# Performance work log

Hardware: AMD Instinct MI355X
Metric: run time of the kernel (lower is better)

The kernel has to match this reference:

```python
import math
import jax
import jax.numpy as jnp
from jax import lax

D_MODEL = 1024
BATCH = 16
SEQ = 256
DEPTH = 4
DEC_BATCH = 8
DEC_SEQ = 2048
PAST_LEN = 256

GRID_W = 64
N_MIXERS = 4
N_LAYERS_MLA = len(range(0, DEPTH, N_MIXERS))
N_LAYERS_DIFF = len(range(1, DEPTH, N_MIXERS))
N_LAYERS_SCONV = len(range(2, DEPTH, N_MIXERS))
N_LAYERS_GMLP = len(range(3, DEPTH, N_MIXERS))
EPS = 1e-6
ROPE_THETA = 10000.0
Q_BLOCK = 128
MLA_HEADS = 8
MLA_NOPE = 128
MLA_ROPE = 64
MLA_V = 128
MLA_Q_LORA = 768
MLA_KV_LORA = 256
DIFF_HEADS = 8
DIFF_HD = D_MODEL // (2 * DIFF_HEADS)
GMLP_WIDTH = D_MODEL
GMLP_CHUNK = 128
GMLP_GROUPS = 8
FFN_HIDDEN = 2816
N_MOD = 6


def _rms(x, g):
    xf = x.astype(jnp.float32)
    y = xf * lax.rsqrt(jnp.mean(xf * xf, axis=-1, keepdims=True) + EPS)
    return (y * g.astype(jnp.float32)).astype(x.dtype)


def _modulate(x, g, shift, scale):
    return _rms(x, g) * (1 + scale) + shift


def _axial_rope_tables(s, rope_dim):
    rows = s // GRID_W
    row = jnp.repeat(jnp.arange(rows, dtype=jnp.float32), GRID_W)
    col = jnp.tile(jnp.arange(GRID_W, dtype=jnp.float32), rows)
    n_freq = rope_dim // 4
    inv_freq = ROPE_THETA ** (-jnp.arange(n_freq, dtype=jnp.float32) / n_freq)
    ang = jnp.concatenate([row[:, None] * inv_freq, col[:, None] * inv_freq], axis=-1)
    return jnp.cos(ang), jnp.sin(ang)


def _rope(x, cos, sin):
    s, half = cos.shape
    bshape = (1, s) + (1,) * (x.ndim - 3) + (half,)
    cos = cos.reshape(bshape)
    sin = sin.reshape(bshape)
    xf = x.astype(jnp.float32)
    x1, x2 = xf[..., :half], xf[..., half:]
    return jnp.concatenate([x1 * cos - x2 * sin, x2 * cos + x1 * sin], axis=-1).astype(x.dtype)


def _dwconv3(x, w):
    xp = jnp.pad(x, ((0, 0), (1, 1), (0, 0)))
    return xp[:, :-2] * w[0] + xp[:, 1:-1] * w[1] + xp[:, 2:] * w[2]


def _attend(q, k, v):
    b, sq, g, h, d = q.shape
    nb = sq // Q_BLOCK
    scale = d ** -0.5
    qb = jnp.moveaxis(q.reshape(b, nb, Q_BLOCK, g, h, d), 1, 0)

    def block(qi):
        s = jnp.einsum('bqghd,bkghd->bghqk', qi, k).astype(jnp.float32) * scale
        p = jax.nn.softmax(s, axis=-1).astype(v.dtype)
        return jnp.einsum('bghqk,bkhe->bqghe', p, v)

    o = lax.map(block, qb)
    return jnp.moveaxis(o, 0, 1).reshape(b, sq, g, h, v.shape[-1])


def _mla(h, rope, ctx, w_down, q_norm, kv_norm, w_uq, w_uk, w_uv, qn_nope, qn_rope, kn_nope, kn_rope, w_o):
    b, s, _ = h.shape
    c_q, c_kv, k_rope = jnp.split(h @ w_down, [MLA_Q_LORA, MLA_Q_LORA + MLA_KV_LORA], axis=-1)
    q = (_rms(c_q, q_norm) @ w_uq).reshape(b, s, MLA_HEADS, MLA_NOPE + MLA_ROPE)
    q_nope = _rms(q[..., :MLA_NOPE], qn_nope)
    q_rope = _rms(q[..., MLA_NOPE:], qn_rope)
    c_kv = _rms(c_kv, kv_norm)
    k_rope = _rms(k_rope, kn_rope)
    if rope is None:
        ckv_all, kr_all = c_kv, k_rope
    else:
        q_rope = _rope(q_rope, *rope)
        ckv_all = jnp.concatenate([ctx[0], c_kv], axis=1)
        kr_all = jnp.concatenate([ctx[1], _rope(k_rope, *rope)], axis=1)
    l = ckv_all.shape[1]
    k_nope = _rms((ckv_all @ w_uk).reshape(b, l, MLA_HEADS, MLA_NOPE), kn_nope)
    k_pe = jnp.broadcast_to(kr_all[:, :, None, :], (b, l, MLA_HEADS, MLA_ROPE))
    k = jnp.concatenate([k_nope, k_pe], axis=-1)[:, :, None]
    v = (ckv_all @ w_uv).reshape(b, l, MLA_HEADS, MLA_V)
    qf = jnp.concatenate([q_nope, q_rope], axis=-1)[:, :, None]
    o = _attend(qf, k, v).reshape(b, s, MLA_HEADS * MLA_V)
    return o @ w_o, c_kv, k_rope


def _diff(h, rope, ctx, lam_init, w_qkv, qn, kn, lq1, lk1, lq2, lk2, head_norm, w_o):
    b, s, _ = h.shape
    q, k, v = jnp.split(h @ w_qkv, 3, axis=-1)
    q = _rms(q.reshape(b, s, 2, DIFF_HEADS, DIFF_HD), qn)
    k = _rms(k.reshape(b, s, 2, DIFF_HEADS, DIFF_HD), kn)
    v = v.reshape(b, s, DIFF_HEADS, 2 * DIFF_HD)
    if rope is None:
        k_all, v_all = k, v
    else:
        q = _rope(q, *rope)
        k_all = jnp.concatenate([ctx[0], _rope(k, *rope)], axis=1)
        v_all = jnp.concatenate([ctx[1], v], axis=1)
    o = _attend(q, k_all, v_all)
    lam = (jnp.exp(jnp.sum(lq1.astype(jnp.float32) * lk1.astype(jnp.float32)))
           - jnp.exp(jnp.sum(lq2.astype(jnp.float32) * lk2.astype(jnp.float32))) + lam_init).astype(o.dtype)
    o = o[:, :, 0] - lam * o[:, :, 1]
    o = _rms(o, head_norm) * (1.0 - lam_init)
    return o.reshape(b, s, D_MODEL) @ w_o, k, v


def _short_conv(h, w_in, conv_w, w_out):
    gb, gc, u = jnp.split(h @ w_in, 3, axis=-1)
    return (gb * _dwconv3(gc * u, conv_w)) @ w_out


def _chunk_gmlp(h, w_in, v_norm, w_s, b_s, w_out):
    b, s, _ = h.shape
    u, v = jnp.split(jax.nn.gelu(h @ w_in), 2, axis=-1)
    v = _rms(v, v_norm).reshape(b, s // GMLP_CHUNK, GMLP_CHUNK, GMLP_GROUPS, GMLP_WIDTH // GMLP_GROUPS)
    mixed = jnp.einsum('gpq,bcqge->bcpge', w_s, v) + b_s.T[None, None, :, :, None]
    return (u * mixed.reshape(b, s, GMLP_WIDTH)) @ w_out


def _conv_ffn(h, w_in, conv_w, conv_b, w_out):
    a = _dwconv3(h @ w_in, conv_w) + conv_b
    g, up = jnp.split(a, 2, axis=-1)
    return (jax.nn.silu(g) * up) @ w_out


def setup_inputs(seed: int = 0) -> dict:
    key = jax.random.key(seed)
    ks = iter(jax.random.split(key, 64))

    def nrm(shape, scale=1.0):
        return jax.random.normal(next(ks), shape, jnp.float32) * scale

    def gain(shape):
        return 1.0 + nrm(shape, 0.02)

    D = D_MODEL
    nA, nB, nC, nD = N_LAYERS_MLA, N_LAYERS_DIFF, N_LAYERS_SCONV, N_LAYERS_GMLP
    return {
        "x_prompt": nrm((BATCH, SEQ, D)),
        "x_sample": nrm((DEC_BATCH, DEC_SEQ, D)),
        "cache_mla_ckv": nrm((DEC_BATCH, nA, PAST_LEN, MLA_KV_LORA)),
        "cache_mla_krope": nrm((DEC_BATCH, nA, PAST_LEN, MLA_ROPE)),
        "cache_diff_k": nrm((DEC_BATCH, nB, PAST_LEN, 2, DIFF_HEADS, DIFF_HD)),
        "cache_diff_v": nrm((DEC_BATCH, nB, PAST_LEN, DIFF_HEADS, 2 * DIFF_HD)),
        "c": nrm((DEC_BATCH, D)),
        "c_ctx": nrm((D,)),
        "ada_w": nrm((DEPTH, D, N_MOD * D), 0.5 * D ** -0.5),
        "ada_b": nrm((DEPTH, N_MOD * D), 0.02),
        "norm1_g": gain((DEPTH, D)),
        "norm2_g": gain((DEPTH, D)),
        "mla_w_down": nrm((nA, D, MLA_Q_LORA + MLA_KV_LORA + MLA_ROPE), D ** -0.5),
        "mla_q_norm": gain((nA, MLA_Q_LORA)),
        "mla_kv_norm": gain((nA, MLA_KV_LORA)),
        "mla_w_uq": nrm((nA, MLA_Q_LORA, MLA_HEADS * (MLA_NOPE + MLA_ROPE)), MLA_Q_LORA ** -0.5),
        "mla_w_uk": nrm((nA, MLA_KV_LORA, MLA_HEADS * MLA_NOPE), MLA_KV_LORA ** -0.5),
        "mla_w_uv": nrm((nA, MLA_KV_LORA, MLA_HEADS * MLA_V), MLA_KV_LORA ** -0.5),
        "mla_qn_nope": gain((nA, MLA_NOPE)),
        "mla_qn_rope": gain((nA, MLA_ROPE)),
        "mla_kn_nope": gain((nA, MLA_NOPE)),
        "mla_kn_rope": gain((nA, MLA_ROPE)),
        "mla_w_o": nrm((nA, MLA_HEADS * MLA_V, D), (MLA_HEADS * MLA_V) ** -0.5),
        "diff_w_qkv": nrm((nB, D, 3 * D), D ** -0.5),
        "diff_qn": gain((nB, DIFF_HD)),
        "diff_kn": gain((nB, DIFF_HD)),
        "diff_lq1": nrm((nB, DIFF_HD), 0.1),
        "diff_lk1": nrm((nB, DIFF_HD), 0.1),
        "diff_lq2": nrm((nB, DIFF_HD), 0.1),
        "diff_lk2": nrm((nB, DIFF_HD), 0.1),
        "diff_head_norm": gain((nB, 2 * DIFF_HD)),
        "diff_w_o": nrm((nB, D, D), D ** -0.5),
        "sconv_w_in": nrm((nC, D, 3 * D), D ** -0.5),
        "sconv_w": nrm((nC, 3, D), 3 ** -0.5),
        "sconv_w_out": nrm((nC, D, D), D ** -0.5),
        "gmlp_w_in": nrm((nD, D, 2 * GMLP_WIDTH), D ** -0.5),
        "gmlp_v_norm": gain((nD, GMLP_WIDTH)),
        "gmlp_w_s": nrm((nD, GMLP_GROUPS, GMLP_CHUNK, GMLP_CHUNK), GMLP_CHUNK ** -0.5),
        "gmlp_b_s": 1.0 + nrm((nD, GMLP_GROUPS, GMLP_CHUNK), 0.01),
        "gmlp_w_out": nrm((nD, GMLP_WIDTH, D), GMLP_WIDTH ** -0.5),
        "ffn_w_in": nrm((DEPTH, D, 2 * FFN_HIDDEN), D ** -0.5),
        "ffn_conv_w": nrm((DEPTH, 3, 2 * FFN_HIDDEN), 3 ** -0.5),
        "ffn_conv_b": nrm((DEPTH, 2 * FFN_HIDDEN), 0.02),
        "ffn_w_out": nrm((DEPTH, FFN_HIDDEN, D), FFN_HIDDEN ** -0.5),
    }


def reference(x_prompt, x_sample, cache_mla_ckv, cache_mla_krope, cache_diff_k, cache_diff_v, c,
              c_ctx, ada_w, ada_b, norm1_g, norm2_g,
              mla_w_down, mla_q_norm, mla_kv_norm, mla_w_uq, mla_w_uk, mla_w_uv,
              mla_qn_nope, mla_qn_rope, mla_kn_nope, mla_kn_rope, mla_w_o,
              diff_w_qkv, diff_qn, diff_kn, diff_lq1, diff_lk1, diff_lq2, diff_lk2, diff_head_norm, diff_w_o,
              sconv_w_in, sconv_w, sconv_w_out,
              gmlp_w_in, gmlp_v_norm, gmlp_w_s, gmlp_b_s, gmlp_w_out,
              ffn_w_in, ffn_conv_w, ffn_conv_b, ffn_w_out):
    s_lat = x_sample.shape[1]
    rope_mla = _axial_rope_tables(s_lat, MLA_ROPE)
    rope_diff = _axial_rope_tables(s_lat, DIFF_HD)
    cond_ctx = jax.nn.silu(c_ctx)[None, :]
    cond_lat = jax.nn.silu(c)
    yp, ys = x_prompt, x_sample
    st_ckv, st_kr, st_dk, st_dv = [], [], [], []
    for i in range(DEPTH):
        kind, j = i % N_MIXERS, i // N_MIXERS
        mod_p = jnp.split((cond_ctx @ ada_w[i] + ada_b[i])[:, None, :], N_MOD, axis=-1)
        mod_s = jnp.split((cond_lat @ ada_w[i] + ada_b[i])[:, None, :], N_MOD, axis=-1)
        hp = _modulate(yp, norm1_g[i], mod_p[0], mod_p[1])
        hs = _modulate(ys, norm1_g[i], mod_s[0], mod_s[1])
        if kind == 0:
            prm = (mla_w_down[j], mla_q_norm[j], mla_kv_norm[j], mla_w_uq[j], mla_w_uk[j], mla_w_uv[j],
                   mla_qn_nope[j], mla_qn_rope[j], mla_kn_nope[j], mla_kn_rope[j], mla_w_o[j])
            mp, ckv_p, kr_p = _mla(hp, None, None, *prm)
            ms, _, _ = _mla(hs, rope_mla, (cache_mla_ckv[:, j], cache_mla_krope[:, j]), *prm)
            st_ckv.append(ckv_p)
            st_kr.append(kr_p)
        elif kind == 1:
            lam_init = 0.8 - 0.6 * math.exp(-0.3 * i)
            prm = (diff_w_qkv[j], diff_qn[j], diff_kn[j], diff_lq1[j], diff_lk1[j], diff_lq2[j], diff_lk2[j],
                   diff_head_norm[j], diff_w_o[j])
            mp, k_p, v_p = _diff(hp, None, None, lam_init, *prm)
            ms, _, _ = _diff(hs, rope_diff, (cache_diff_k[:, j], cache_diff_v[:, j]), lam_init, *prm)
            st_dk.append(k_p)
            st_dv.append(v_p)
        elif kind == 2:
            prm = (sconv_w_in[j], sconv_w[j], sconv_w_out[j])
# ... rest of the reference not shown
```

## Files before the change

### kernel.hip

```cpp
#include <hip/hip_runtime.h>
#include <hip/hip_cooperative_groups.h>
#include <cstdio>
namespace cg = cooperative_groups;

#define LAS __attribute__((address_space(3)))
typedef unsigned short bf16_t;
typedef short bf16x8 __attribute__((ext_vector_type(8)));
typedef float f32x4 __attribute__((ext_vector_type(4)));
typedef unsigned u32x4 __attribute__((ext_vector_type(4)));
typedef unsigned u32x2 __attribute__((ext_vector_type(2)));

#ifndef SYNC_MODE
#define SYNC_MODE 1
#endif

constexpr int T = 20480, TP = 4096, D = 1024, KVT = 22528, LLAT = 2304;
constexpr int NTHREADS = 512;
constexpr int LDS_BYTES = 131072 + 64;
constexpr float EPS = 1e-6f;
constexpr float LOG2E = 1.4426950408889634f;

constexpr size_t OW_DOWN = 0, OW_UQ = 1310720, OW_UKV = 2490368, OW_OMLA = 3014656, OW_QKV = 4063232, OW_ODIFF = 7208960,
                 OW_SIN = 8257536, OW_SOUT = 11403264, OW_GIN = 12451840, OW_GS = 14548992, OW_GOUT = 14680064, OW_FFN = 15728640,
                 FFN_STRIDE = 8650752, FIN_ELEMS = 5767168;
constexpr size_t WS_W = 0, WS_MOD = 100663296, WS_ROPE = 101548032, WS_H = 102072320, WS_AR = 148209664, WS_BAR = 372342784, WS_GST = WS_BAR + 16384, WS_END = WS_GST + 81920;
constexpr size_t A_CQ = 0, A_KVIN = 31457280, A_KR = 42991616, A_DN = 45875200, A_QH = 45875200, A_KH = A_QH + 62914560, A_VT = A_KH + 69206016;
constexpr size_t D_QH = 0, D_KH = 41943040, D_VT = 88080384, D_O2 = 134217728;
constexpr size_t F_ACT = 0, F_HALO = 115343360;
constexpr size_t O_CKV = 20971520, O_KR = 22020096, O_DK = 22282240, O_DV = 26476544;

struct Params { const float* in[44]; float* out; unsigned char* ws; };
typedef const __attribute__((address_space(4))) Params* KP;

__device__ __forceinline__ int tidx() { int t = (int)threadIdx.x; asm volatile("" : "+v"(t)); return t; }
__device__ __forceinline__ int bidx() { int b = (int)blockIdx.x; asm volatile("" : "+s"(b)); return b; }
__device__ __forceinline__ unsigned cvt_pk_bf16(float lo, float hi) { unsigned r; asm volatile("v_cvt_pk_bf16_f32 %0, %1, %2" : "=v"(r) : "v"(lo), "v"(hi)); return r; }
__device__ __forceinline__ unsigned cvt_pk_bf16_mf(float lo, float hi) { unsigned r; asm volatile("v_cvt_pk_bf16_f32 %0, %1, %2\n\ts_nop 1" : "=v"(r) : "v"(lo), "v"(hi)); return r; }
__device__ __forceinline__ bf16_t f2bf(float x) { return (bf16_t)(cvt_pk_bf16(x, 0.f) & 0xffffu); }
__device__ __forceinline__ float bf2f(unsigned b) { return __uint_as_float(b << 16); }
__device__ __forceinline__ float bflo(unsigned w) { return __uint_as_float(w << 16); }
__device__ __forceinline__ float bfhi(unsigned w) { return __uint_as_float(w & 0xffff0000u); }
__device__ __forceinline__ float wave_sum(float v) {
#pragma unroll
    for (int o = 32; o >= 1; o >>= 1) v += __shfl_xor(v, o);
    return v;
}
__device__ __forceinline__ float silu_f(float x) { return x * __builtin_amdgcn_rcpf(1.0f + __builtin_amdgcn_exp2f(-x * LOG2E)); }
__device__ __forceinline__ float gelu_tanh_f(float x) {
    const float z = 0.7978845608028654f * (x + 0.044715f * x * x * x);
    const float e = __builtin_amdgcn_exp2f(2.0f * LOG2E * z);
    const float th = 1.0f - 2.0f * __builtin_amdgcn_rcpf(e + 1.0f);
    return 0.5f * x * (1.0f + th);
}
__device__ __forceinline__ const float* xrow(const float* xp, const float* xs, int row) { return row < TP ? xp + (size_t)row * D : xs + (size_t)(row - TP) * D; }
__device__ __forceinline__ int kvrow_of(int row) { if (row < TP) return row; const int r = row - TP; return TP + (r >> 11) * LLAT + 256 + (r & 2047); }

namespace pg8 {
constexpr int BM = 256, BK = 64, HALF = 128, HTB = HALF * BK * 2, NXCD = 8, WGM = 8;
__device__ __forceinline__ int lds_byte(int r, int c) { const int st = (r >> 4) * 2 + (c >> 5), rr = r & 15, cc = c & 31, ob = rr * 64 + cc * 2; return st * 1024 + (ob ^ (((ob >> 9) & 1) << 5)); }
__device__ __forceinline__ void stage_rc(int b, int& R, int& C) { const int st = b / 1024, sb = b % 1024, swz = sb ^ (((sb >> 9) & 1) << 5); R = (st >> 1) * 16 + swz / 64; C = (st & 1) * 32 + (swz % 64) / 2; }
__device__ __forceinline__ int perm32(int rho) { const int n = rho >> 4, i = rho & 15; return 8 * (i >> 2) + 4 * n + (i & 3); }
struct Unit { int pm, pn; };
struct Gemm { const bf16_t* A; const bf16_t* Bt; int M, N, K; };
struct StaticOrder {
    int nM, nN, nwg, G, c;
    __device__ void init(int M, int N, int G_, int c_) { nM = M / BM; nN = N / BM; nwg = nM * nN; G = G_; c = c_; }
    __device__ bool next(int i, Unit& u) const {
        const long L = (long)i * G + c; if (L >= nwg) return false;
        int wgid = (int)L; { const int q = nwg / NXCD, r = nwg % NXCD, xcd = wgid % NXCD, off = wgid / NXCD; wgid = (xcd < r ? xcd * (q + 1) : r * (q + 1) + (xcd - r) * q) + off; }
        const int nig = WGM * nN, gid = wgid / nig, fm = gid * WGM, gsz = (nM - fm) < WGM ? (nM - fm) : WGM;
        u.pm = fm + ((wgid % nig) % gsz); u.pn = (wgid % nig) / gsz; return true;
    }
};

struct PanelOrder {
    int c, round;
    __device__ __forceinline__ bool next(int i, Unit& u) const {
        if (i > 0) return false;
        const int xcd = c & 7, idx = c >> 3;
        if (round == 0) { u.pm = xcd * 8 + (idx >> 2); u.pn = idx & 3; return true; }
        if (c >= 64) return false;
        u.pm = 64 + xcd * 2 + (idx >> 2); u.pn = idx & 3; return true;
    }
};
template <class Epi, class Sched>
__device__ __forceinline__ void gemm_phase(LAS unsigned char* lds, const Gemm g, const Sched& S, const Epi& E) {
    const int tid = tidx(), wid = __builtin_amdgcn_readfirstlane(tid >> 6), lane = tid & 63, wr = wid >> 2, wc = wid & 3, fr = lane & 15, fq = lane >> 4;
    int K = g.K; asm volatile("" : "+s"(K)); const int nt = K / BK;
    unsigned voffA[2], voffB[2];
#pragma unroll
    for (int i = 0; i < 2; ++i) { int R, C; stage_rc(tid * 16 + i * 8192, R, C); const int Rb = Epi::PERM ? ((R & ~31) + perm32(R & 31)) : R;
        const int Ra = Epi::APERM ? (128 * (R >> 6) + 8 * (R & 15) + ((R >> 4) & 3)) : R;
        voffA[i] = (unsigned)(Ra * K + C) * 2u; voffB[i] = (unsigned)(Rb * K + C) * 2u; }
    const size_t kstep = (size_t)(BK * 2);
    const size_t hstepB = (size_t)HALF * K * 2;
    const size_t hstepA = Epi::APERM ? (size_t)4 * K * 2 : hstepB;
    const size_t tstep = 2 * hstepB;
    const unsigned ldsw = (unsigned)wid * 1024u;
    const int aoff = lds_byte(wr * 64 + fr, fq * 8), boff = lds_byte(wc * 32 + fr, fq * 8);
#define PG8_SA(b, h) (((b) * 2 + (h)) * HTB)
#define PG8_SB(b, h) ((4 + (b) * 2 + (h)) * HTB)
#define PG8_STAGE(bufoff, gbase, voff) do { _Pragma("unroll") for (int _i = 0; _i < 2; ++_i) \
        __builtin_amdgcn_global_load_lds((const unsigned*)((const char*)(gbase) + (voff)[_i]), (LAS unsigned*)(lds + (bufoff) + ldsw + _i * 8192), 16, 0, 0); } while (0)
#define PG8_LDA(dst, b, h) do { _Pragma("unroll") for (int m = 0; m < 4; ++m) _Pragma("unroll") for (int k = 0; k < 2; ++k) dst[m][k] = *(const LAS bf16x8*)(lds + PG8_SA(b, h) + aoff + m * 2048 + k * 1024); } while (0)
#define PG8_LDB(dst, b, h) do { _Pragma("unroll") for (int n = 0; n < 2; ++n) _Pragma("unroll") for (int k = 0; k < 2; ++k) dst[n][k] = *(const LAS bf16x8*)(lds + PG8_SB(b, h) + boff + n * 2048 + k * 1024); } while (0)
#define PG8_MMA(ai, bj, At, Bt) do { __builtin_amdgcn_s_setprio(1); _Pragma("unroll") for (int m = 0; m < 4; ++m) _Pragma("unroll") for (int n = 0; n < 2; ++n) _Pragma("unroll") for (int k = 0; k < 2; ++k) \
        acc[ai][bj][m][n] = __builtin_amdgcn_mfma_f32_16x16x32_bf16(Bt[n][k], At[m][k], acc[ai][bj][m][n], 0, 0, 0); __builtin_amdgcn_s_setprio(0); } while (0)
#define PG8_WAIT_V(n) asm volatile("s_waitcnt vmcnt(" #n ")" ::: "memory")
#define PG8_WAIT_L(n) asm volatile("s_waitcnt lgkmcnt(" #n ")" ::: "memory")
#define PG8_BAR __builtin_amdgcn_s_barrier()
#define PG8_SCHED __builtin_amdgcn_sched_barrier(0)
    Unit cur, nxt; int ui = 0;
    if (!S.next(0, cur)) return;
    f32x4 acc[2][2][4][2];
#pragma unroll
    for (int a = 0; a < 2; ++a)
#pragma unroll
        for (int b = 0; b < 2; ++b)
#pragma unroll
            for (int m = 0; m < 4; ++m)
// ... 514 lines not shown
          for (int j = 0; j < 4; ++j) { pc[2 * j] = bflo(a[j]) * bflo(b[j]); pc[2 * j + 1] = bfhi(a[j]) * bfhi(b[j]); } }
        if (pos > 0) { const u32x4 a = *(const u32x4*)(r - 3072 + 1024 + c0), b = *(const u32x4*)(r - 3072 + 2048 + c0);
#pragma unroll
            for (int j = 0; j < 4; ++j) { pm[2 * j] = bflo(a[j]) * bflo(b[j]); pm[2 * j + 1] = bfhi(a[j]) * bfhi(b[j]); } }
        else {
#pragma unroll
            for (int j = 0; j < 8; ++j) pm[j] = 0.f; }
        if (pos < len - 1) { const u32x4 a = *(const u32x4*)(r + 3072 + 1024 + c0), b = *(const u32x4*)(r + 3072 + 2048 + c0);
#pragma unroll
            for (int j = 0; j < 4; ++j) { pn[2 * j] = bflo(a[j]) * bflo(b[j]); pn[2 * j + 1] = bfhi(a[j]) * bfhi(b[j]); } }
        else {
#pragma unroll
            for (int j = 0; j < 8; ++j) pn[j] = 0.f; }
        float o[8];
#pragma unroll
        for (int j = 0; j < 8; ++j) { const float g = (j & 1) ? bfhi(gb[j >> 1]) : bflo(gb[j >> 1]);
            o[j] = g * (cw[c0 + j] * pm[j] + cw[1024 + c0 + j] * pc[j] + cw[2048 + c0 + j] * pn[j]); }
        u32x4 w; w.x = cvt_pk_bf16(o[0], o[1]); w.y = cvt_pk_bf16(o[2], o[3]); w.z = cvt_pk_bf16(o[4], o[5]); w.w = cvt_pk_bf16(o[6], o[7]);
        *(u32x4*)(H + (size_t)t * D + c0) = w;
    }
}

__device__ void phase_gmlp_spatial(KP p, LAS unsigned char* lds) {
    const int tid = tidx(), wid = tid >> 6, lane = tid & 63, gq = lane >> 4, c = lane & 15;
    const bf16_t* UV = (const bf16_t*)(p->ws + WS_AR); bf16_t* H = (bf16_t*)(p->ws + WS_H);
    const bf16_t* WS_ = (const bf16_t*)(p->ws + WS_W) + OW_GS;
    const float* vn = p->in[36]; const float* bs = p->in[38];
    LAS float* rq = (LAS float*)lds;
    LAS unsigned char* vt = lds + 1024;
    for (int unit = bidx(); unit < 160 * 8; unit += gridDim.x) {
        const int ck = unit >> 3, g = unit & 7, t0 = ck * 128;
        __syncthreads();
        if (tid < 128) rq[tid] = rsqrtf(((const float*)(p->ws + WS_GST))[t0 + tid] * (1.0f / 1024.0f) + EPS);
        __syncthreads();
#pragma unroll
        for (int i = 0; i < 4; ++i) { const int idx = tid + 512 * i, q = idx & 127, pc = idx >> 7;
            const u32x4 a = *(const u32x4*)(UV + (size_t)(t0 + q) * 2048 + 1024 + g * 128 + pc * 8); const float r = rq[q];
#pragma unroll
            for (int j = 0; j < 4; ++j) { const int e = pc * 8 + 2 * j;
                *(LAS bf16_t*)(vt + e * 272 + q * 2) = f2bf(bflo(a[j]) * r * vn[g * 128 + e]);
                *(LAS bf16_t*)(vt + (e + 1) * 272 + q * 2) = f2bf(bfhi(a[j]) * r * vn[g * 128 + e + 1]); } }
        __syncthreads();
        f32x4 acc[8];
#pragma unroll
        for (int et = 0; et < 8; ++et) acc[et] = (f32x4){0.f, 0.f, 0.f, 0.f};
        const int pp = wid * 16 + c;
#pragma unroll
        for (int ks = 0; ks < 4; ++ks) {
            const bf16x8 bfr = *(const bf16x8*)(WS_ + (size_t)(g * 128 + pp) * 128 + ks * 32 + gq * 8);
#pragma unroll
            for (int et = 0; et < 8; ++et) { const bf16x8 afr = *(const LAS bf16x8*)(vt + (et * 16 + c) * 272 + (ks * 32 + gq * 8) * 2);
                acc[et] = __builtin_amdgcn_mfma_f32_16x16x32_bf16(afr, bfr, acc[et], 0, 0, 0); }
        }
        const float bias = bs[g * 128 + pp]; const int tok = t0 + pp;
#pragma unroll
        for (int et = 0; et < 8; ++et) { const int e = g * 128 + et * 16 + 4 * gq; const u32x2 uu = *(const u32x2*)(UV + (size_t)tok * 2048 + e);
            u32x2 w; w.x = cvt_pk_bf16(bflo(uu.x) * (acc[et][0] + bias), bfhi(uu.x) * (acc[et][1] + bias)); w.y = cvt_pk_bf16(bflo(uu.y) * (acc[et][2] + bias), bfhi(uu.y) * (acc[et][3] + bias));
            *(u32x2*)(H + (size_t)tok * D + e) = w; }
    }
}

__device__ void ffn_fix_panel(KP p, int layer, int pm) {
    const float* __restrict__ HALO = (const float*)(p->ws + WS_AR + F_HALO); bf16_t* __restrict__ ACT = (bf16_t*)(p->ws + WS_AR + F_ACT);
    const float* __restrict__ cw = p->in[41] + (size_t)layer * 3 * 5632; const float* __restrict__ cb = p->in[42] + (size_t)layer * 5632;
#pragma unroll 2
    for (int i = tidx(); i < 4 * 704; i += NTHREADS) {
        const int e = i / 704, ch = (i - e * 704) * 4, eg = 4 * pm + e, run = eg >> 1, lastt = eg & 1;
        const int tok = run * 128 + (lastt ? 127 : 0);
        int pos, len; if (tok < TP) { pos = tok & 255; len = 256; } else { pos = (tok - TP) & 2047; len = 2048; }
        const float* hr = HALO + (size_t)(run * 4) * 5632;
        const f32x4 z = (f32x4){0.f, 0.f, 0.f, 0.f};
        f32x4 gp, gc, gnx, up, uc, unx;
        if (!lastt) { gc = *(const f32x4*)(hr + ch); uc = *(const f32x4*)(hr + 2816 + ch); gnx = *(const f32x4*)(hr + 5632 + ch); unx = *(const f32x4*)(hr + 5632 + 2816 + ch);
            if (pos > 0) { gp = *(const f32x4*)(hr - 5632 + ch); up = *(const f32x4*)(hr - 5632 + 2816 + ch); } else { gp = z; up = z; } }
        else { gp = *(const f32x4*)(hr + 2 * 5632 + ch); up = *(const f32x4*)(hr + 2 * 5632 + 2816 + ch); gc = *(const f32x4*)(hr + 3 * 5632 + ch); uc = *(const f32x4*)(hr + 3 * 5632 + 2816 + ch);
            if (pos < len - 1) { gnx = *(const f32x4*)(hr + 4 * 5632 + ch); unx = *(const f32x4*)(hr + 4 * 5632 + 2816 + ch); } else { gnx = z; unx = z; } }
        const f32x4 cg = *(const f32x4*)(cw + ch) * gp + *(const f32x4*)(cw + 5632 + ch) * gc + *(const f32x4*)(cw + 11264 + ch) * gnx + *(const f32x4*)(cb + ch);
        const f32x4 cu = *(const f32x4*)(cw + 2816 + ch) * up + *(const f32x4*)(cw + 5632 + 2816 + ch) * uc + *(const f32x4*)(cw + 11264 + 2816 + ch) * unx + *(const f32x4*)(cb + 2816 + ch);
        u32x2 w; w.x = cvt_pk_bf16(silu_f(cg[0]) * cu[0], silu_f(cg[1]) * cu[1]); w.y = cvt_pk_bf16(silu_f(cg[2]) * cu[2], silu_f(cg[3]) * cu[3]);
        *(u32x2*)(ACT + (size_t)tok * 2816 + ch) = w;
    }
}

template <int DQK, int QT, int KEYS>
__device__ __forceinline__ void attn_unit(LAS unsigned char* lds, const bf16_t* Qp, int qstride, const bf16_t* Kp, int kstride, const bf16_t* VTp, int L, bf16_t* Op, int ostride, int nq) {
    constexpr int KBYTES = KEYS * DQK * 2, VBYTES = 128 * KEYS * 2, STAGE = KBYTES + VBYTES, VG = KEYS / 32;
    constexpr int KPC = DQK / 8, NKP = 64 * KPC / 512, NKS = DQK / 32;
    const int tid = tidx(), wid = tid >> 6, lane = tid & 63, g = lane >> 4, c = lane & 15;
    const int q0 = wid * 16 * QT;
    const int fbase = c * 64 + ((g << 4) ^ ((c >> 3) << 5));
    const bool active = __builtin_amdgcn_readfirstlane(q0) < nq;
    bf16x8 qf[QT][NKS];
#pragma unroll
    for (int qt = 0; qt < QT; ++qt)
#pragma unroll
        for (int ks = 0; ks < NKS; ++ks) qf[qt][ks] = active ? *(const bf16x8*)(Qp + (size_t)(q0 + qt * 16 + c) * qstride + ks * 32 + g * 8) : (bf16x8){0, 0, 0, 0, 0, 0, 0, 0};
    f32x4 o[QT][8];
#pragma unroll
    for (int qt = 0; qt < QT; ++qt)
#pragma unroll
        for (int et = 0; et < 8; ++et) o[qt][et] = (f32x4){0.f, 0.f, 0.f, 0.f};
    float lsum[QT];
#pragma unroll
    for (int qt = 0; qt < QT; ++qt) lsum[qt] = 0.f;
    const int nt = L / KEYS;
    constexpr int NKD = (KEYS / 16) * NKS / 8, NVD = 8 * VG / 8;
    const int wv = __builtin_amdgcn_readfirstlane(wid);
    const int drr = lane >> 2, dlp = (lane & 3) ^ ((drr >> 3) << 1);
    unsigned kdo[NKD], vdo[NVD];
#pragma unroll
    for (int i_ = 0; i_ < NKD; ++i_) { const int st_ = wv + 8 * i_, rg_ = st_ / NKS, cs_ = st_ % NKS; kdo[i_] = (unsigned)((rg_ * 16 + drr) * kstride + (cs_ * 4 + dlp) * 8) * 2u; }
#pragma unroll
    for (int i_ = 0; i_ < NVD; ++i_) { const int st_ = wv + 8 * i_, eg_ = st_ / VG, k2_ = st_ % VG; vdo[i_] = (unsigned)((eg_ * 16 + drr) * L + (k2_ * 4 + dlp) * 8) * 2u; }
#define ATT_DMA(t, stg) do { const char* kt_ = (const char*)(Kp + (size_t)(t) * KEYS * kstride); const char* vt_ = (const char*)(VTp + (t) * KEYS); \
        _Pragma("unroll") for (int i_ = 0; i_ < NKD; ++i_) __builtin_amdgcn_global_load_lds((const unsigned*)(kt_ + kdo[i_]), (LAS unsigned*)(lds + (stg) * STAGE + (wv + 8 * i_) * 1024), 16, 0, 0); \
        _Pragma("unroll") for (int i_ = 0; i_ < NVD; ++i_) __builtin_amdgcn_global_load_lds((const unsigned*)(vt_ + vdo[i_]), (LAS unsigned*)(lds + (stg) * STAGE + KBYTES + (wv + 8 * i_) * 1024), 16, 0, 0); } while (0)
    __syncthreads();
    ATT_DMA(0, 0);
    asm volatile("s_waitcnt vmcnt(0)" ::: "memory");
    __syncthreads();
    for (int t = 0; t < nt; ++t) {
        if (t + 1 < nt) ATT_DMA(t + 1, (t + 1) & 1);
        LAS unsigned char* kb = lds + (t & 1) * STAGE; LAS unsigned char* vb = kb + KBYTES;
        if (active) {
#pragma unroll 1
            for (int k2 = 0; k2 < VG; ++k2) {
                LAS unsigned char* kg = kb + k2 * (2 * NKS * 1024); LAS unsigned char* vg = vb + k2 * 1024;
                f32x4 s[QT][2];
#pragma unroll
                for (int qt = 0; qt < QT; ++qt) { s[qt][0] = (f32x4){0.f, 0.f, 0.f, 0.f}; s[qt][1] = (f32x4){0.f, 0.f, 0.f, 0.f}; }
#pragma unroll
                for (int kk = 0; kk < 2; ++kk)
#pragma unroll
                    for (int ks = 0; ks < NKS; ++ks) { const bf16x8 kf = *(const LAS bf16x8*)(kg + fbase + (kk * NKS + ks) * 1024);
#pragma unroll
                        for (int qt = 0; qt < QT; ++qt) s[qt][kk] = __builtin_amdgcn_mfma_f32_16x16x32_bf16(kf, qf[qt][ks], s[qt][kk], 0, 0, 0); }
                bf16x8 pb[QT];
#pragma unroll
                for (int qt = 0; qt < QT; ++qt) {
#pragma unroll
                    for (int i = 0; i < 4; ++i) { s[qt][0][i] = __builtin_amdgcn_exp2f(s[qt][0][i]); s[qt][1][i] = __builtin_amdgcn_exp2f(s[qt][1][i]); }
                    const f32x4 ps4 = s[qt][0] + s[qt][1]; lsum[qt] += (ps4[0] + ps4[1]) + (ps4[2] + ps4[3]);
                    u32x4 w; w.x = cvt_pk_bf16_mf(s[qt][0][0], s[qt][0][1]); w.y = cvt_pk_bf16_mf(s[qt][0][2], s[qt][0][3]); w.z = cvt_pk_bf16_mf(s[qt][1][0], s[qt][1][1]); w.w = cvt_pk_bf16_mf(s[qt][1][2], s[qt][1][3]);
                    pb[qt] = __builtin_bit_cast(bf16x8, w); }
#pragma unroll
                for (int et = 0; et < 8; ++et) { const bf16x8 vf = *(const LAS bf16x8*)(vg + fbase + (et * VG) * 1024);
#pragma unroll
                    for (int qt = 0; qt < QT; ++qt) o[qt][et] = __builtin_amdgcn_mfma_f32_16x16x32_bf16(vf, pb[qt], o[qt][et], 0, 0, 0); }
            }
        }
        asm volatile("s_waitcnt vmcnt(0)" ::: "memory");
        __syncthreads();
    }
#undef ATT_DMA
    if (active) {
#pragma unroll
        for (int qt = 0; qt < QT; ++qt) {
            float l = lsum[qt]; l += __shfl_xor(l, 16); l += __shfl_xor(l, 32); const float inv = 1.0f / l;
            bf16_t* orow = Op + (size_t)(q0 + qt * 16 + c) * ostride + 4 * g;
#pragma unroll
            for (int et = 0; et < 8; ++et) { const f32x4 v = o[qt][et] * inv; u32x2 w; w.x = cvt_pk_bf16(v[0], v[1]); w.y = cvt_pk_bf16(v[2], v[3]); *(u32x2*)(orow + et * 16) = w; }
        }
    }
}

template <int DQK, int QT, int KEYS>
__device__ void phase_attn(LAS unsigned char* lds, const bf16_t* Qh, const bf16_t* Kh, const bf16_t* VT, bf16_t* O, int nh, int stride, int ostride) {
    constexpr int QB = 128 * QT, NQB = 2048 / QB;
    const int nlat = 8 * nh * NQB, ntot = nlat + 16 * nh;
    for (int u = bidx(); u < ntot; u += gridDim.x) {
        int h, tok0, kv0, L, nq; size_t vtb;
        if (u < nlat) { const int qb = u % NQB; h = (u / NQB) % nh; const int b = (u / NQB) / nh; tok0 = TP + b * 2048 + qb * QB; kv0 = TP + b * LLAT; L = LLAT; nq = QB;
            vtb = (size_t)TP * 1024 + (size_t)b * (1024 * LLAT) + (size_t)(h & 7) * 128 * LLAT; }
        else { const int v = u - nlat; h = v % nh; const int b = v / nh; tok0 = b * 256; kv0 = tok0; L = 256; nq = 256; vtb = (size_t)b * (1024 * 256) + (size_t)(h & 7) * 128 * 256; }
        attn_unit<DQK, QT, KEYS>(lds, Qh + (size_t)tok0 * stride + h * DQK, stride, Kh + (size_t)kv0 * stride + h * DQK, stride, VT + vtb, L, O + (size_t)tok0 * ostride + h * 128, ostride, nq);
    }
}


#define XB_TMO      128
#define XB_XCNT(j)  (256  + 64 * (j))
#define XB_XSUB(j)  (1280 + 64 * (j))
#define XB_XGEN(j)  (2304 + 64 * (j))
#define XB_TOP      3328
#define XB_TOPGEN   3392
#define XCD_BAR_WORDS 3456
#define XB_SPIN_CAP (1u << 22)
__device__ __forceinline__ unsigned xb_ld(unsigned* p)              { return __hip_atomic_load(p, __ATOMIC_RELAXED, __HIP_MEMORY_SCOPE_AGENT); }
__device__ __forceinline__ unsigned xb_add(unsigned* p, unsigned v) { return __hip_atomic_fetch_add(p, v, __ATOMIC_RELAXED, __HIP_MEMORY_SCOPE_AGENT); }
__device__ __forceinline__ unsigned xb_xcc_id() { return (unsigned)__builtin_amdgcn_s_getreg((3 << 11) | 20) & 0xFu; }
#define XB_SPIN(cond, bar) do { unsigned _sp = 0; while (cond) { __builtin_amdgcn_s_sleep(1); \
    if ((++_sp & 255u) == 0u) { if (xb_ld(&(bar)[XB_TMO])) break; if (_sp > XB_SPIN_CAP) { atomicAdd(&(bar)[XB_TMO], 1u); break; } } } } while (0)
struct XcdBarrier { unsigned* bar; unsigned x; volatile LAS unsigned* st; };
__device__ __forceinline__ XcdBarrier xcd_barrier_post(unsigned* bar, volatile LAS unsigned* st) {
    XcdBarrier b; b.bar = bar; b.x = xb_xcc_id(); b.st = st;
    if (threadIdx.x == 0) (void)xb_add(&bar[XB_XCNT(b.x)], 1u);
    return b;
}
__device__ __forceinline__ void xcd_barrier_complete(unsigned* bar, unsigned x, unsigned& nloc, unsigned& nx) {
    const unsigned G = gridDim.x * gridDim.y * gridDim.z;
    unsigned sum, cnt, mine, sp = 0u;
    for (;;) {
        sum = 0u; cnt = 0u; mine = 0u;
#pragma unroll
        for (unsigned j = 0; j < 16; ++j) { const unsigned c = xb_ld(&bar[XB_XCNT(j)]); sum += c; cnt += (c > 0u) ? 1u : 0u; mine = (j == x) ? c : mine; }
        if (sum == G) break;
        __builtin_amdgcn_s_sleep(1);
        if ((++sp & 255u) == 0u) { if (xb_ld(&bar[XB_TMO])) break; if (sp > XB_SPIN_CAP) { atomicAdd(&bar[XB_TMO], 1u); break; } }
    }
    nloc = mine > 0u ? mine : 1u; nx = cnt > 0u ? cnt : 1u;
}
__device__ __forceinline__ void xcd_barrier(const XcdBarrier& b) {
    asm volatile("s_waitcnt vmcnt(0)" ::: "memory");
    __syncthreads();
    if (threadIdx.x == 0) {
        unsigned* bar = b.bar;
        __builtin_amdgcn_s_waitcnt(0);
        unsigned nloc = b.st[0], nx = b.st[1];
        if (nloc == 0u) { xcd_barrier_complete(bar, b.x, nloc, nx); b.st[0] = nloc; b.st[1] = nx; }
        const unsigned old = xb_add(&bar[XB_XSUB(b.x)], 1u);
        const unsigned gen = old / nloc;
        if (old + 1u == (gen + 1u) * nloc) {
            __builtin_amdgcn_fence(__ATOMIC_RELEASE, "agent");
            asm volatile("s_waitcnt vmcnt(0)" ::: "memory");
            const unsigned og = xb_add(&bar[XB_TOP], 1u);
            const unsigned tg = og / nx;
            if (og + 1u == (tg + 1u) * nx) xb_add(&bar[XB_TOPGEN], 1u);
            else XB_SPIN(xb_ld(&bar[XB_TOPGEN]) == tg, bar);
            __builtin_amdgcn_fence(__ATOMIC_ACQUIRE, "agent");
            xb_add(&bar[XB_XGEN(b.x)], 1u);
            asm volatile("s_waitcnt vmcnt(0)" ::: "memory");
        } else {
            XB_SPIN(xb_ld(&bar[XB_XGEN(b.x)]) == gen, bar);
            __builtin_amdgcn_fence(__ATOMIC_ACQUIRE, "agent");
            asm volatile("s_waitcnt vmcnt(0)" ::: "memory");
        }
    }
    __syncthreads();
}

enum { K_P0 = 0, K_NORM1 = 1, K_GDOWN = 2, K_POSTDOWN = 3, K_GUQKV = 4, K_MLAPREP = 5, K_ATT192 = 6, K_GO = 7, K_GO2 = 8,
       K_NORM1D = 9, K_GQKV = 10, K_DPREP = 11, K_ATT64 = 12, K_DCOMB = 13, K_GSIN = 15, K_SCONV = 16, K_GGIN = 19, K_GMLP = 20,
       K_NORM2 = 22, K_GFFN = 23, K_GFFNOUT = 24, K_GFFNOUT2 = 25 };
constexpr int NPHASES = 42;
__device__ __forceinline__ void decode_phase(int ph, int& kind, int& layer) {
    if (ph == 0) { kind = K_P0; layer = 0; return; }
    int i;
    if (ph < 13) { layer = 0; i = ph - 1; if (i < 8) { kind = 1 + i; return; } i -= 8; }
    else if (ph < 24) { layer = 1; i = ph - 13; if (i < 7) { kind = i < 5 ? 9 + i : (i == 5 ? K_GO : K_GO2); return; } i -= 7; }
    else if (ph < 33) { layer = 2; i = ph - 24; if (i < 5) { kind = i == 0 ? K_NORM1 : (i == 1 ? K_GSIN : (i == 2 ? K_SCONV : (i == 3 ? K_GO : K_GO2))); return; } i -= 5; }
    else { layer = 3; i = ph - 33; if (i < 5) { kind = i == 0 ? K_NORM1 : (i == 1 ? K_GGIN : (i == 2 ? K_GMLP : (i == 3 ? K_GO : K_GO2))); return; } i -= 5; }
    kind = K_NORM2 + i;
}
#ifndef ENMASK
#define ENMASK 0xffffffffffffffffull
#endif
#define EN(k) ((ENMASK >> (k)) & 1ull)
#ifndef DUP_MASK
#define DUP_MASK 0ull
#endif
#ifndef ATT64_QT
#define ATT64_QT 4
#endif
#ifndef EXTRA_SYNCS
#define EXTRA_SYNCS 0
#endif

__global__ void __launch_bounds__(NTHREADS) mega(Params p_, int lo, int hi) {
    extern __shared__ __attribute__((aligned(16))) unsigned char smem[];
    LAS unsigned char* lds = (LAS unsigned char*)smem;
    cg::grid_group grid = cg::this_grid();
    const int G = gridDim.x, bid = bidx();
    volatile LAS unsigned* xst = (volatile LAS unsigned*)(lds + 131072);
    if (threadIdx.x < 4) xst[threadIdx.x] = 0u;
    __syncthreads();
    const XcdBarrier xbar = xcd_barrier_post((unsigned*)(p_.ws + WS_BAR), xst);
    if (hi < 0) grid.sync();
#define SEAM(first_) do { xcd_barrier(xbar); } while (0)
#define GEMM(EpiT, Aptr, Bptr, M_, N_, K_, ...) do { pg8::Gemm g_{(Aptr), (Bptr), (M_), (N_), (K_)}; pg8::StaticOrder S_; S_.init((M_), (N_), G, bid); EpiT E_{__VA_ARGS__}; pg8::gemm_phase<EpiT, pg8::StaticOrder>(lds, g_, S_, E_); } while (0)
    for (int ph = lo; ph < hi; ++ph) {
        int kind, layer; decode_phase(ph, kind, layer);
        KP p = (KP)__builtin_amdgcn_kernarg_segment_ptr(); asm volatile("" : "+s"(p));
        bf16_t* W = (bf16_t*)(p->ws + WS_W);
        bf16_t* H = (bf16_t*)(p->ws + WS_H);
        unsigned char* AR = p->ws + WS_AR;
        const float* MOD = (const float*)(p->ws + WS_MOD);
        const bool dup = (DUP_MASK >> ph) & 1ull; const bool fast = (G == 256);
        for (int rep = 0; rep < (dup ? 2 : 1); ++rep) {
        float* Yo = (dup && rep == 0) ? (float*)(AR + F_HALO + 14417920) : p->out;
        switch (kind) {
        case K_P0: if (EN(0)) phase0(p, lds); break;
        case K_NORM1: if (EN(1)) phase_norm(p, layer, 0, layer == 0, (fast && layer > 0) ? 16384 : 0, T, G, bid); break;
        case K_NORM1D: if (EN(1)) { phase_norm(p, layer, 0, 0, fast ? 16384 : 0, T, G, bid); phase_diff_cache(p); } break;
        case K_NORM2: if (EN(1)) phase_norm(p, layer, 1, 0, fast ? 16384 : 0, T, G, bid); break;
        case K_GDOWN: if (EN(2)) GEMM(EpiF32Plain, H, W + OW_DOWN, T, 1280, 1024, (float*)(AR + A_DN), 1280); break;
        case K_POSTDOWN: if (EN(3)) phase_mla_post_down(p); break;
        case K_GUQKV: case K_GSIN: {
            const bool uq = kind == K_GUQKV;
            if (EN(4)) GEMM(EpiBf16<0>, uq ? (const bf16_t*)(AR + A_CQ) : (const bf16_t*)H, W + (uq ? OW_UQ : OW_SIN), T, uq ? 1536 : 3072, uq ? 768 : 1024, uq ? (bf16_t*)(AR + A_QH) : (bf16_t*)AR, uq ? 1536 : 3072, (float*)nullptr, 0);
            if (uq && EN(5)) GEMM(EpiKV, (const bf16_t*)(AR + A_KVIN), W + OW_UKV, KVT, 2048, 256, (bf16_t*)(AR + A_KH), H);
        } break;
        case K_MLAPREP: if (EN(6)) { phase_mla_headprep(p); phase_vtrans(lds, H, (bf16_t*)(AR + A_VT)); } break;
        case K_ATT192: if (EN(7)) phase_attn<192, 2, 64>(lds, (const bf16_t*)(AR + A_QH), (const bf16_t*)(AR + A_KH), (const bf16_t*)(AR + A_VT), H, 8, 1536, 1024); break;
        case K_GO: case K_GFFNOUT: case K_GO2: case K_GFFNOUT2: {
            const bool f = (kind == K_GFFNOUT || kind == K_GFFNOUT2), r2 = (kind == K_GO2 || kind == K_GFFNOUT2);
            const size_t woff = f ? OW_FFN + (size_t)layer * FFN_STRIDE + FIN_ELEMS : (layer == 0 ? OW_OMLA : (layer == 1 ? OW_ODIFF : (layer == 2 ? OW_SOUT : OW_GOUT)));
            const bf16_t* Ap = f ? (const bf16_t*)(AR + F_ACT) : (const bf16_t*)H; const int Kd = f ? 2816 : 1024;
            const float* gatep = MOD + (size_t)(layer * 9) * 6144 + (f ? 5120 : 2048); const int frst = (!f && layer == 0) ? 1 : 0;
            if (fast) {
                pg8::PanelOrder S_; S_.c = bid; S_.round = r2 ? 1 : 0; Unit u0;
                if (S_.next(0, u0)) {
                    if (f) { ffn_fix_panel(p, layer, u0.pm); asm volatile("s_waitcnt vmcnt(0)" ::: "memory"); __syncthreads(); }
                    pg8::Gemm g_{Ap, W + woff, T, 1024, Kd}; EpiResid E_{p->in[0], p->in[1], p->out, p->out, gatep, frst};
                    if (EN(8)) pg8::gemm_phase<EpiResid, pg8::PanelOrder>(lds, g_, S_, E_);
                } else if (r2) {
                    if (!(f && layer == 3)) phase_norm(p, f ? layer + 1 : layer, f ? 0 : 1, 0, 0, 16384, G - 64, bid - 64);
                    if (layer < 3 && f) { conv_next(p, lds, layer + 1, 0, G - 64, bid - 64); conv_next(p, lds, layer + 1, 1, G - 64, bid - 64); }
                }
            } else if (!r2) {
                if (f) { pg8::StaticOrder S0; S0.init(T, 1024, G, bid); Unit u0;
                    for (int i = 0; S0.next(i, u0); ++i) ffn_fix_panel(p, layer, u0.pm);
                    asm volatile("s_waitcnt vmcnt(0)" ::: "memory"); __syncthreads(); }
                if (EN(8)) GEMM(EpiResid, Ap, W + woff, T, 1024, Kd, p->in[0], p->in[1], p->out, p->out, gatep, frst);
                if (layer < 3) conv_next(p, lds, layer + 1, f ? 1 : 0, G, bid);
            }
        } break;
        case K_GQKV: if (EN(9)) GEMM(EpiQKV, H, W + OW_QKV, T, 3072, 1024, (bf16_t*)(AR + D_QH), (bf16_t*)(AR + D_KH), (bf16_t*)(AR + D_O2), p->out + O_DV); break;
        case K_DPREP: if (EN(10)) { phase_diff_headprep(p); phase_vtrans(lds, (const bf16_t*)(AR + D_O2), (bf16_t*)(AR + D_VT)); } break;
        case K_ATT64: if (EN(11)) phase_attn<64, ATT64_QT, 128>(lds, (const bf16_t*)(AR + D_QH), (const bf16_t*)(AR + D_KH), (const bf16_t*)(AR + D_VT), (bf16_t*)(AR + D_O2), 16, 1024, 2048); break;
        case K_DCOMB: if (EN(12)) phase_diff_combine(p); break;
        case K_SCONV: if (EN(13)) phase_sconv_ew(p); break;
        case K_GGIN: if (EN(14)) GEMM(EpiBf16<1>, H, W + OW_GIN, T, 2048, 1024, (bf16_t*)AR, 2048, (float*)(p->ws + WS_GST), 4); break;
        case K_GMLP: if (EN(15)) phase_gmlp_spatial(p, lds); break;
        case K_GFFN: if (EN(16)) GEMM(EpiFFN, H, W + OW_FFN + (size_t)layer * FFN_STRIDE, T, 5632, 1024, (bf16_t*)(AR + F_ACT), (float*)(AR + F_HALO), p->in[41] + (size_t)layer * 3 * 5632, p->in[42] + (size_t)layer * 5632); break;
        default: break;
        }
        if (dup && rep == 0) SEAM(0);
        }
        if (ph == 0) for (int e = 0; e < EXTRA_SYNCS; ++e) SEAM(0);
        if (ph + 1 < hi) SEAM(ph == lo);
    }
}

extern "C" void kernel_launch(void* const* d_in, const int* in_sizes, int n_in, void* d_out, int out_size, void* d_ws, size_t ws_size, hipStream_t stream) {
    static int grid_blocks = 0;
    if (!grid_blocks) {
        if (n_in != 44 || ws_size < WS_END) { fprintf(stderr, "kernel_launch: unexpected n_in %d / ws_size %zu (need %zu)\n", n_in, ws_size, (size_t)WS_END); }
        int dev = 0, cus = 0, per_cu = 0;
        hipGetDevice(&dev);
        hipDeviceGetAttribute(&cus, hipDeviceAttributeMultiprocessorCount, dev);
        hipFuncSetAttribute((const void*)mega, hipFuncAttributeMaxDynamicSharedMemorySize, LDS_BYTES);
        hipOccupancyMaxActiveBlocksPerMultiprocessor(&per_cu, (const void*)mega, NTHREADS, LDS_BYTES);
        if (per_cu < 1) per_cu = 1;
        grid_blocks = cus * per_cu;
        (void)hipGetLastError();
    }
    Params p{};
    for (int i = 0; i < 44; ++i) p.in[i] = (const float*)d_in[i];
    p.out = (float*)d_out; p.ws = (unsigned char*)d_ws;
    (void)hipMemsetAsync((unsigned char*)d_ws + WS_BAR, 0, XCD_BAR_WORDS * 4, stream);
    int lo = 0, hi = NPHASES;
    void* args[] = {&p, &lo, &hi};
    hipError_t e = hipLaunchCooperativeKernel((const void*)mega, dim3(grid_blocks), dim3(NTHREADS), args, LDS_BYTES, stream);
    if (e != hipSuccess) fprintf(stderr, "cooperative launch failed: %s (grid %d)\n", hipGetErrorString(e), grid_blocks);
}
```

Measured before the change: 3.902 ms.

## Fuse differential-attention combine into paired-map attention unit and skip combine phase

The differential attention kernel now handles both softmax maps of a head inside one work unit (NMAP=2), loading both key images into LDS and reusing the shared V tile. The lambda-weighted subtraction, per-head RMS norm and scaling happen in the attention epilogue and write straight to H, so the separate combine phase and its grid-wide sync are skipped. It also removes the s_nop padding after bf16 packing in the P conversion. The cost is more registers and LDS per unit (QT=4) and fewer, larger work units, which can hurt occupancy and load balance.

```diff
diff --git a/kernel.hip b/kernel.hip
--- a/kernel.hip
+++ b/kernel.hip
@@ -35,7 +35,6 @@
 __device__ __forceinline__ int tidx() { int t = (int)threadIdx.x; asm volatile("" : "+v"(t)); return t; }
 __device__ __forceinline__ int bidx() { int b = (int)blockIdx.x; asm volatile("" : "+s"(b)); return b; }
 __device__ __forceinline__ unsigned cvt_pk_bf16(float lo, float hi) { unsigned r; asm volatile("v_cvt_pk_bf16_f32 %0, %1, %2" : "=v"(r) : "v"(lo), "v"(hi)); return r; }
-__device__ __forceinline__ unsigned cvt_pk_bf16_mf(float lo, float hi) { unsigned r; asm volatile("v_cvt_pk_bf16_f32 %0, %1, %2\n\ts_nop 1" : "=v"(r) : "v"(lo), "v"(hi)); return r; }
 __device__ __forceinline__ bf16_t f2bf(float x) { return (bf16_t)(cvt_pk_bf16(x, 0.f) & 0xffffu); }
 __device__ __forceinline__ float bf2f(unsigned b) { return __uint_as_float(b << 16); }
 __device__ __forceinline__ float bflo(unsigned w) { return __uint_as_float(w << 16); }
@@ -716,19 +715,19 @@
     }
 }
 
-template <int DQK, int QT, int KEYS>
-__device__ __forceinline__ void attn_unit(LAS unsigned char* lds, const bf16_t* Qp, int qstride, const bf16_t* Kp, int kstride, const bf16_t* VTp, int L, bf16_t* Op, int ostride, int nq) {
-    constexpr int KBYTES = KEYS * DQK * 2, VBYTES = 128 * KEYS * 2, STAGE = KBYTES + VBYTES, VG = KEYS / 32;
+template <int DQK, int QT, int KEYS, int NMAP>
+__device__ __forceinline__ void attn_unit(LAS unsigned char* lds, const bf16_t* Qp, int qstride, const bf16_t* Kp, int kstride, const bf16_t* VTp, int L, bf16_t* Op, int ostride, int nq, float lam, const float* hnp, float hsc) {
+    constexpr int KIMG = KEYS * DQK * 2, KBYTES = NMAP * KIMG, QM = QT / NMAP, VBYTES = 128 * KEYS * 2, STAGE = KBYTES + VBYTES, VG = KEYS / 32;
     constexpr int KPC = DQK / 8, NKP = 64 * KPC / 512, NKS = DQK / 32;
     const int tid = tidx(), wid = tid >> 6, lane = tid & 63, g = lane >> 4, c = lane & 15;
-    const int q0 = wid * 16 * QT;
+    const int q0 = wid * 16 * QM;
     const int fbase = c * 64 + ((g << 4) ^ ((c >> 3) << 5));
     const bool active = __builtin_amdgcn_readfirstlane(q0) < nq;
     bf16x8 qf[QT][NKS];
 #pragma unroll
     for (int qt = 0; qt < QT; ++qt)
 #pragma unroll
-        for (int ks = 0; ks < NKS; ++ks) qf[qt][ks] = active ? *(const bf16x8*)(Qp + (size_t)(q0 + qt * 16 + c) * qstride + ks * 32 + g * 8) : (bf16x8){0, 0, 0, 0, 0, 0, 0, 0};
+        for (int ks = 0; ks < NKS; ++ks) qf[qt][ks] = active ? *(const bf16x8*)(Qp + (qt / QM) * 512 + (size_t)(q0 + (qt % QM) * 16 + c) * qstride + ks * 32 + g * 8) : (bf16x8){0, 0, 0, 0, 0, 0, 0, 0};
     f32x4 o[QT][8];
 #pragma unroll
     for (int qt = 0; qt < QT; ++qt)
@@ -747,7 +746,7 @@
 #pragma unroll
     for (int i_ = 0; i_ < NVD; ++i_) { const int st_ = wv + 8 * i_, eg_ = st_ / VG, k2_ = st_ % VG; vdo[i_] = (unsigned)((eg_ * 16 + drr) * L + (k2_ * 4 + dlp) * 8) * 2u; }
 #define ATT_DMA(t, stg) do { const char* kt_ = (const char*)(Kp + (size_t)(t) * KEYS * kstride); const char* vt_ = (const char*)(VTp + (t) * KEYS); \
-        _Pragma("unroll") for (int i_ = 0; i_ < NKD; ++i_) __builtin_amdgcn_global_load_lds((const unsigned*)(kt_ + kdo[i_]), (LAS unsigned*)(lds + (stg) * STAGE + (wv + 8 * i_) * 1024), 16, 0, 0); \
+        _Pragma("unroll") for (int m_ = 0; m_ < NMAP; ++m_) _Pragma("unroll") for (int i_ = 0; i_ < NKD; ++i_) __builtin_amdgcn_global_load_lds((const unsigned*)(kt_ + m_ * 1024 + kdo[i_]), (LAS unsigned*)(lds + (stg) * STAGE + m_ * KIMG + (wv + 8 * i_) * 1024), 16, 0, 0); \
         _Pragma("unroll") for (int i_ = 0; i_ < NVD; ++i_) __builtin_amdgcn_global_load_lds((const unsigned*)(vt_ + vdo[i_]), (LAS unsigned*)(lds + (stg) * STAGE + KBYTES + (wv + 8 * i_) * 1024), 16, 0, 0); } while (0)
     __syncthreads();
     ATT_DMA(0, 0);
@@ -766,16 +765,18 @@
 #pragma unroll
                 for (int kk = 0; kk < 2; ++kk)
 #pragma unroll
-                    for (int ks = 0; ks < NKS; ++ks) { const bf16x8 kf = *(const LAS bf16x8*)(kg + fbase + (kk * NKS + ks) * 1024);
-#pragma unroll
-                        for (int qt = 0; qt < QT; ++qt) s[qt][kk] = __builtin_amdgcn_mfma_f32_16x16x32_bf16(kf, qf[qt][ks], s[qt][kk], 0, 0, 0); }
+                    for (int ks = 0; ks < NKS; ++ks) {
+#pragma unroll
+                        for (int m = 0; m < NMAP; ++m) { const bf16x8 kf = *(const LAS bf16x8*)(kg + m * KIMG + fbase + (kk * NKS + ks) * 1024);
+#pragma unroll
+                            for (int qi = 0; qi < QM; ++qi) s[m * QM + qi][kk] = __builtin_amdgcn_mfma_f32_16x16x32_bf16(kf, qf[m * QM + qi][ks], s[m * QM + qi][kk], 0, 0, 0); } }
                 bf16x8 pb[QT];
 #pragma unroll
                 for (int qt = 0; qt < QT; ++qt) {
 #pragma unroll
                     for (int i = 0; i < 4; ++i) { s[qt][0][i] = __builtin_amdgcn_exp2f(s[qt][0][i]); s[qt][1][i] = __builtin_amdgcn_exp2f(s[qt][1][i]); }
                     const f32x4 ps4 = s[qt][0] + s[qt][1]; lsum[qt] += (ps4[0] + ps4[1]) + (ps4[2] + ps4[3]);
-                    u32x4 w; w.x = cvt_pk_bf16_mf(s[qt][0][0], s[qt][0][1]); w.y = cvt_pk_bf16_mf(s[qt][0][2], s[qt][0][3]); w.z = cvt_pk_bf16_mf(s[qt][1][0], s[qt][1][1]); w.w = cvt_pk_bf16_mf(s[qt][1][2], s[qt][1][3]);
+                    u32x4 w; w.x = cvt_pk_bf16(s[qt][0][0], s[qt][0][1]); w.y = cvt_pk_bf16(s[qt][0][2], s[qt][0][3]); w.z = cvt_pk_bf16(s[qt][1][0], s[qt][1][1]); w.w = cvt_pk_bf16(s[qt][1][2], s[qt][1][3]);
                     pb[qt] = __builtin_bit_cast(bf16x8, w); }
 #pragma unroll
                 for (int et = 0; et < 8; ++et) { const bf16x8 vf = *(const LAS bf16x8*)(vg + fbase + (et * VG) * 1024);
@@ -788,26 +789,42 @@
     }
 #undef ATT_DMA
     if (active) {
-#pragma unroll
-        for (int qt = 0; qt < QT; ++qt) {
-            float l = lsum[qt]; l += __shfl_xor(l, 16); l += __shfl_xor(l, 32); const float inv = 1.0f / l;
-            bf16_t* orow = Op + (size_t)(q0 + qt * 16 + c) * ostride + 4 * g;
-#pragma unroll
-            for (int et = 0; et < 8; ++et) { const f32x4 v = o[qt][et] * inv; u32x2 w; w.x = cvt_pk_bf16(v[0], v[1]); w.y = cvt_pk_bf16(v[2], v[3]); *(u32x2*)(orow + et * 16) = w; }
+        if constexpr (NMAP == 1) {
+#pragma unroll
+            for (int qt = 0; qt < QT; ++qt) {
+                float l = lsum[qt]; l += __shfl_xor(l, 16); l += __shfl_xor(l, 32); const float inv = 1.0f / l;
+                bf16_t* orow = Op + (size_t)(q0 + qt * 16 + c) * ostride + 4 * g;
+#pragma unroll
+                for (int et = 0; et < 8; ++et) { const f32x4 v = o[qt][et] * inv; u32x2 w; w.x = cvt_pk_bf16(v[0], v[1]); w.y = cvt_pk_bf16(v[2], v[3]); *(u32x2*)(orow + et * 16) = w; }
+            }
+        } else {
+#pragma unroll
+            for (int qi = 0; qi < QM; ++qi) {
+                float l0 = lsum[qi], l1 = lsum[QM + qi];
+                l0 += __shfl_xor(l0, 16); l0 += __shfl_xor(l0, 32); l1 += __shfl_xor(l1, 16); l1 += __shfl_xor(l1, 32);
+                const float i0 = 1.0f / l0, i1 = lam / l1; float ss = 0.f;
+#pragma unroll
+                for (int et = 0; et < 8; ++et) { const f32x4 v = o[qi][et] * i0 - o[QM + qi][et] * i1; o[qi][et] = v; ss += (v[0] * v[0] + v[1] * v[1]) + (v[2] * v[2] + v[3] * v[3]); }
+                ss += __shfl_xor(ss, 16); ss += __shfl_xor(ss, 32);
+                const float rs = rsqrtf(ss * (1.0f / 128.0f) + EPS) * hsc;
+                bf16_t* orow = Op + (size_t)(q0 + qi * 16 + c) * ostride + 4 * g;
+#pragma unroll
+                for (int et = 0; et < 8; ++et) { const f32x4 v = o[qi][et] * rs * *(const f32x4*)(hnp + et * 16 + 4 * g); u32x2 w; w.x = cvt_pk_bf16(v[0], v[1]); w.y = cvt_pk_bf16(v[2], v[3]); *(u32x2*)(orow + et * 16) = w; }
+            }
         }
     }
 }
 
-template <int DQK, int QT, int KEYS>
-__device__ void phase_attn(LAS unsigned char* lds, const bf16_t* Qh, const bf16_t* Kh, const bf16_t* VT, bf16_t* O, int nh, int stride, int ostride) {
-    constexpr int QB = 128 * QT, NQB = 2048 / QB;
+template <int DQK, int QT, int KEYS, int NMAP>
+__device__ void phase_attn(LAS unsigned char* lds, const bf16_t* Qh, const bf16_t* Kh, const bf16_t* VT, bf16_t* O, int nh, int stride, int ostride, float lam, const float* hnp, float hsc) {
+    constexpr int QB = 128 * QT / NMAP, NQB = 2048 / QB;
     const int nlat = 8 * nh * NQB, ntot = nlat + 16 * nh;
     for (int u = bidx(); u < ntot; u += gridDim.x) {
         int h, tok0, kv0, L, nq; size_t vtb;
         if (u < nlat) { const int qb = u % NQB; h = (u / NQB) % nh; const int b = (u / NQB) / nh; tok0 = TP + b * 2048 + qb * QB; kv0 = TP + b * LLAT; L = LLAT; nq = QB;
             vtb = (size_t)TP * 1024 + (size_t)b * (1024 * LLAT) + (size_t)(h & 7) * 128 * LLAT; }
         else { const int v = u - nlat; h = v % nh; const int b = v / nh; tok0 = b * 256; kv0 = tok0; L = 256; nq = 256; vtb = (size_t)b * (1024 * 256) + (size_t)(h & 7) * 128 * 256; }
-        attn_unit<DQK, QT, KEYS>(lds, Qh + (size_t)tok0 * stride + h * DQK, stride, Kh + (size_t)kv0 * stride + h * DQK, stride, VT + vtb, L, O + (size_t)tok0 * ostride + h * 128, ostride, nq);
+        attn_unit<DQK, QT, KEYS, NMAP>(lds, Qh + (size_t)tok0 * stride + h * DQK, stride, Kh + (size_t)kv0 * stride + h * DQK, stride, VT + vtb, L, O + (size_t)tok0 * ostride + h * 128, ostride, nq, lam, hnp, hsc);
     }
 }
 
@@ -920,6 +937,7 @@
         unsigned char* AR = p->ws + WS_AR;
         const float* MOD = (const float*)(p->ws + WS_MOD);
         const bool dup = (DUP_MASK >> ph) & 1ull; const bool fast = (G == 256);
+        if (kind == K_DCOMB) continue;
         for (int rep = 0; rep < (dup ? 2 : 1); ++rep) {
         float* Yo = (dup && rep == 0) ? (float*)(AR + F_HALO + 14417920) : p->out;
         switch (kind) {
@@ -935,7 +953,7 @@
             if (uq && EN(5)) GEMM(EpiKV, (const bf16_t*)(AR + A_KVIN), W + OW_UKV, KVT, 2048, 256, (bf16_t*)(AR + A_KH), H);
         } break;
         case K_MLAPREP: if (EN(6)) { phase_mla_headprep(p); phase_vtrans(lds, H, (bf16_t*)(AR + A_VT)); } break;
-        case K_ATT192: if (EN(7)) phase_attn<192, 2, 64>(lds, (const bf16_t*)(AR + A_QH), (const bf16_t*)(AR + A_KH), (const bf16_t*)(AR + A_VT), H, 8, 1536, 1024); break;
+        case K_ATT192: if (EN(7)) phase_attn<192, 2, 64, 1>(lds, (const bf16_t*)(AR + A_QH), (const bf16_t*)(AR + A_KH), (const bf16_t*)(AR + A_VT), H, 8, 1536, 1024, 0.f, (const float*)nullptr, 0.f); break;
         case K_GO: case K_GFFNOUT: case K_GO2: case K_GFFNOUT2: {
             const bool f = (kind == K_GFFNOUT || kind == K_GFFNOUT2), r2 = (kind == K_GO2 || kind == K_GFFNOUT2);
             const size_t woff = f ? OW_FFN + (size_t)layer * FFN_STRIDE + FIN_ELEMS : (layer == 0 ? OW_OMLA : (layer == 1 ? OW_ODIFF : (layer == 2 ? OW_SOUT : OW_GOUT)));
@@ -961,8 +979,11 @@
         } break;
         case K_GQKV: if (EN(9)) GEMM(EpiQKV, H, W + OW_QKV, T, 3072, 1024, (bf16_t*)(AR + D_QH), (bf16_t*)(AR + D_KH), (bf16_t*)(AR + D_O2), p->out + O_DV); break;
         case K_DPREP: if (EN(10)) { phase_diff_headprep(p); phase_vtrans(lds, (const bf16_t*)(AR + D_O2), (bf16_t*)(AR + D_VT)); } break;
-        case K_ATT64: if (EN(11)) phase_attn<64, ATT64_QT, 128>(lds, (const bf16_t*)(AR + D_QH), (const bf16_t*)(AR + D_KH), (const bf16_t*)(AR + D_VT), (bf16_t*)(AR + D_O2), 16, 1024, 2048); break;
-        case K_DCOMB: if (EN(12)) phase_diff_combine(p); break;
+        case K_ATT64: if (EN(11)) {
+            const int ln = tidx() & 63; const float lam_init = 0.8f - 0.6f * expf(-0.3f);
+            const float d1 = wave_sum(p->in[26][ln] * p->in[27][ln]), d2 = wave_sum(p->in[28][ln] * p->in[29][ln]);
+            phase_attn<64, 4, 128, 2>(lds, (const bf16_t*)(AR + D_QH), (const bf16_t*)(AR + D_KH), (const bf16_t*)(AR + D_VT), H, 8, 1024, 1024, expf(d1) - expf(d2) + lam_init, p->in[30], 1.0f - lam_init); } break;
+        case K_DCOMB: break;
         case K_SCONV: if (EN(13)) phase_sconv_ew(p); break;
         case K_GGIN: if (EN(14)) GEMM(EpiBf16<1>, H, W + OW_GIN, T, 2048, 1024, (bf16_t*)AR, 2048, (float*)(p->ws + WS_GST), 4); break;
         case K_GMLP: if (EN(15)) phase_gmlp_spatial(p, lds); break;
```

Measured after the change: 3.868 ms. About the same (-0.9%).
